# Optimization experiments

Hardware: AMD Instinct MI355X
Metric: run time of the kernel (lower is better)

Reference implementation:

```python
"""Hybrid decoder trunk: 4 pre-RMSNorm residual layers (YOCO-style dual path).

Layers 0..N_A-1 : chunked causal gMLP spatial-gating token mixer + causal ConvFFN.
After layer N_A-1: one shared K/V/forget-gate side computed from the residual stream.
Layers N_A..DEPTH-1 : forgetting attention (FoX) reading the shared K/V/forget-gate
                     cumulative sums, own query/output-gate projections, + ConvFFN.
Final RMSNorm.

Input  x: (BATCH, SEQ, D_MODEL) float32
Output  : (BATCH, SEQ, D_MODEL)
"""
import jax, jax.numpy as jnp
from jax import lax

D_MODEL = 2048
BATCH = 4
SEQ = 4096
DEPTH = 4

N_A = DEPTH // 2
N_B = DEPTH - N_A

CHUNK = 128
A_WIDTH = D_MODEL
A_GROUPS = 16
A_GROUP_DIM = A_WIDTH // A_GROUPS

N_HEADS = 16
HEAD_DIM = 128
ATT_WIDTH = N_HEADS * HEAD_DIM
Q_BLOCK = 128

FFN_DIM = 5632
CONV_W = 3

EPS = 1e-6


def rmsnorm(x, g):
    xf = x.astype(jnp.float32)
    r = lax.rsqrt(jnp.mean(xf * xf, axis=-1, keepdims=True) + EPS)
    return (xf * r).astype(x.dtype) * g


def chunked_gmlp(xn, w_in, v_norm, w_s, b_s, w_out):
    """u * (W_s v + b) with W_s a per-group causal (lower-triangular) CHUNK x CHUNK matrix."""
    B, S, _ = xn.shape
    z = jax.nn.gelu(xn @ w_in, approximate=False)
    u, v = jnp.split(z, 2, axis=-1)
    v = rmsnorm(v, v_norm)
    v = v.reshape(B, S // CHUNK, CHUNK, A_GROUPS, A_GROUP_DIM)
    causal = jnp.tril(jnp.ones((CHUNK, CHUNK), dtype=bool))
    w = jnp.where(causal[None], w_s, jnp.zeros_like(w_s))
    mixed = jnp.einsum('gts,bnsgc->bntgc', w, v) + b_s.T[:, :, None]
    gated = u * mixed.reshape(B, S, A_WIDTH)
    return gated @ w_out


def conv_ffn(xn, w_up, conv_w, conv_b, w_down):
    """up-projection -> causal depthwise conv (width 3) -> SiLU gate * value -> down."""
    S = xn.shape[1]
    h = xn @ w_up
    hp = jnp.pad(h, ((0, 0), (CONV_W - 1, 0), (0, 0)))
    h = sum(hp[:, k:k + S] * conv_w[k] for k in range(CONV_W)) + conv_b
    gate, val = jnp.split(h, 2, axis=-1)
    return (jax.nn.silu(gate) * val) @ w_down


def fox_shared_kv(h, kv_norm, w_kvf, b_f, k_norm):
    """Shared key side: keys (QK-normed), values, cumulative log forget gates."""
    B, S, _ = h.shape
    xn = rmsnorm(h, kv_norm)
    kvf = xn @ w_kvf
    k = kvf[..., :ATT_WIDTH].reshape(B, S, N_HEADS, HEAD_DIM)
    v = kvf[..., ATT_WIDTH:2 * ATT_WIDTH].reshape(B, S, N_HEADS, HEAD_DIM)
    f = kvf[..., 2 * ATT_WIDTH:] + b_f
    k = rmsnorm(k, k_norm).transpose(0, 2, 1, 3)
    v = v.transpose(0, 2, 1, 3)
    log_f = jax.nn.log_sigmoid(f.astype(jnp.float32))
    c = jnp.cumsum(log_f, axis=1).transpose(0, 2, 1)
    return k, v, c


def forgetting_attention(xn, w_qg, q_norm, w_out, k, v, c):
    """softmax(q.k/sqrt(d) + c[t] - c[s]) over s <= t, swept in 128-query blocks."""
    B, S, _ = xn.shape
    qg = xn @ w_qg
    q, g = jnp.split(qg, 2, axis=-1)
    q = rmsnorm(q.reshape(B, S, N_HEADS, HEAD_DIM), q_norm).transpose(0, 2, 1, 3)
    scale = HEAD_DIM ** -0.5
    outs = []
    for i in range(S // Q_BLOCK):
        lo, hi = i * Q_BLOCK, (i + 1) * Q_BLOCK
        qb = q[:, :, lo:hi]
        kb = k[:, :, :hi]
        vb = v[:, :, :hi]
        s = (jnp.einsum('bhqd,bhkd->bhqk', qb, kb).astype(jnp.float32) * scale
             + c[:, :, lo:hi, None] - c[:, :, None, :hi])
        mask = (lo + jnp.arange(Q_BLOCK))[:, None] >= jnp.arange(hi)[None, :]
        s = jnp.where(mask, s, -jnp.inf)
        p = jax.nn.softmax(s, axis=-1).astype(vb.dtype)
        outs.append(jnp.einsum('bhqk,bhkd->bhqd', p, vb))
    o = jnp.concatenate(outs, axis=2).transpose(0, 2, 1, 3).reshape(B, S, ATT_WIDTH)
    o = o * jax.nn.sigmoid(g)
    return o @ w_out


def setup_inputs(seed: int = 0) -> dict:
    key = jax.random.key(seed)
    ks = jax.random.split(key, 24)
    f32 = jnp.float32

    def nrm(k, shape, scale):
        return jax.random.normal(k, shape, f32) * scale

    def gain(k, shape):
        return 1.0 + 0.02 * jax.random.normal(k, shape, f32)

    return {
        "x": jax.random.normal(ks[0], (BATCH, SEQ, D_MODEL), f32),
        "a_norm": gain(ks[1], (N_A, D_MODEL)),
        "a_w_in": nrm(ks[2], (N_A, D_MODEL, 2 * A_WIDTH), D_MODEL ** -0.5),
        "a_v_norm": gain(ks[3], (N_A, A_WIDTH)),
        "a_w_s": nrm(ks[4], (N_A, A_GROUPS, CHUNK, CHUNK), 0.5 * CHUNK ** -0.5),
        "a_b_s": 1.0 + 0.1 * jax.random.normal(ks[5], (N_A, A_GROUPS, CHUNK), f32),
        "a_w_out": nrm(ks[6], (N_A, A_WIDTH, D_MODEL), A_WIDTH ** -0.5),
        "kv_norm": gain(ks[7], (D_MODEL,)),
        "w_kvf": nrm(ks[8], (D_MODEL, 2 * ATT_WIDTH + N_HEADS), D_MODEL ** -0.5),
        "b_f": jax.random.uniform(ks[9], (N_HEADS,), f32, 2.0, 5.0),
        "k_norm": gain(ks[10], (HEAD_DIM,)),
        "b_norm": gain(ks[11], (N_B, D_MODEL)),
        "b_w_qg": nrm(ks[12], (N_B, D_MODEL, 2 * ATT_WIDTH), D_MODEL ** -0.5),
        "q_norm": gain(ks[13], (N_B, HEAD_DIM)),
        "b_w_out": nrm(ks[14], (N_B, ATT_WIDTH, D_MODEL), ATT_WIDTH ** -0.5),
        "f_norm": gain(ks[15], (DEPTH, D_MODEL)),
        "f_w_up": nrm(ks[16], (DEPTH, D_MODEL, 2 * FFN_DIM), D_MODEL ** -0.5),
        "f_conv_w": jnp.zeros((DEPTH, CONV_W, 2 * FFN_DIM), f32).at[:, CONV_W - 1].set(1.0)
                    + nrm(ks[17], (DEPTH, CONV_W, 2 * FFN_DIM), 0.3),
        "f_conv_b": nrm(ks[18], (DEPTH, 2 * FFN_DIM), 0.01),
        "f_w_down": nrm(ks[19], (DEPTH, FFN_DIM, D_MODEL), FFN_DIM ** -0.5),
        "final_norm": gain(ks[20], (D_MODEL,)),
    }


def reference(x, a_norm, a_w_in, a_v_norm, a_w_s, a_b_s, a_w_out,
              kv_norm, w_kvf, b_f, k_norm,
              b_norm, b_w_qg, q_norm, b_w_out,
              f_norm, f_w_up, f_conv_w, f_conv_b, f_w_down, final_norm):
    h = x
    k_sh = v_sh = c_sh = None
    for l in range(DEPTH):
        if l < N_A:
            h = h + chunked_gmlp(rmsnorm(h, a_norm[l]), a_w_in[l], a_v_norm[l],
                                 a_w_s[l], a_b_s[l], a_w_out[l])
        else:
            j = l - N_A
            h = h + forgetting_attention(rmsnorm(h, b_norm[j]), b_w_qg[j], q_norm[j],
                                         b_w_out[j], k_sh, v_sh, c_sh)
        h = h + conv_ffn(rmsnorm(h, f_norm[l]), f_w_up[l], f_conv_w[l],
                         f_conv_b[l], f_w_down[l])
        if l == N_A - 1:
            k_sh, v_sh, c_sh = fox_shared_kv(h, kv_norm, w_kvf, b_f, k_norm)
    return rmsnorm(h, final_norm)
```

## Files before the change

kernel.hip:

```cpp
#include <hip/hip_runtime.h>
#include <hip/hip_cooperative_groups.h>
#include <hip/hip_bf16.h>
#include <cstdio>
#include <cstdint>
namespace cg = cooperative_groups;
#ifndef PROBE
#define PROBE 0
#endif
__device__ __forceinline__ int opaque_tid() { int t = threadIdx.x; asm volatile("" : "+v"(t)); return t; }
namespace pg8 {
#define PG8_LAS __attribute__((address_space(3)))
typedef unsigned short bf16_t;
typedef short bf16x8 __attribute__((ext_vector_type(8)));
typedef float f32x4 __attribute__((ext_vector_type(4)));
typedef unsigned u32x4 __attribute__((ext_vector_type(4)));
constexpr int BM = 256, BK = 64, HALF = 128, HTB = HALF * BK * 2  , STAGE_BYTES = 8 * HTB, NXCD = 8, WGM = 8;

__host__ __device__ __forceinline__ int lds_byte(int r, int c) { const int st = (r >> 4) * 2 + (c >> 5), rr = r & 15, cc = c & 31, ob = rr * 64 + cc * 2; return st * 1024 + (ob ^ (((ob >> 9) & 1) << 5)); }
__host__ __device__ __forceinline__ void stage_rc(int b, int& R, int& C) { const int st = b / 1024, sb = b % 1024, swz = sb ^ (((sb >> 9) & 1) << 5); R = (st >> 1) * 16 + swz / 64; C = (st & 1) * 32 + (swz % 64) / 2; }
__host__ __device__ __forceinline__ int perm32(int rho) { const int n = rho >> 4, i = rho & 15; return 8 * (i >> 2) + 4 * n + (i & 3); }

struct Unit { int pm, pn; };
struct Gemm { const bf16_t* A; const bf16_t* Bt; int M, N, K; };

struct StaticOrder {
    int nM, nN, nwg, G, c;
    __host__ __device__ void init(int M, int N, int G_, int c_) { nM = M / BM; nN = N / BM; nwg = nM * nN; G = G_; c = c_; }
    __host__ __device__ bool next(int i, Unit& u) const {
        const long L = (long)i * G + c; if (L >= nwg) return false;
        int wgid = (int)L; { const int q = nwg / NXCD, r = nwg % NXCD, xcd = wgid % NXCD, off = wgid / NXCD; wgid = (xcd < r ? xcd * (q + 1) : r * (q + 1) + (xcd - r) * q) + off; }
        const int nig = WGM * nN, gid = wgid / nig, fm = gid * WGM, gsz = (nM - fm) < WGM ? (nM - fm) : WGM;
// ... 7 lines not shown
typedef float f32x2 __attribute__((ext_vector_type(2)));
__device__ __forceinline__ f32x2 gelu_pk(f32x2 v) {
    const f32x2 av = __builtin_elementwise_abs(v), d = av * 0.2316418882f + 1.0f;
    f32x2 t; t.x = __builtin_amdgcn_rcpf(d.x); t.y = __builtin_amdgcn_rcpf(d.y);
    f32x2 q = t * 0.5307027145f + (-0.7265760135f); q = q * t + 0.7107068705f; q = q * t + (-0.142248368f); q = q * t + 0.127414796f; q = q * t;
    const f32x2 s = (v * v) * (-0.72134752044f);
    f32x2 e; e.x = __builtin_amdgcn_exp2f(s.x); e.y = __builtin_amdgcn_exp2f(s.y);
    const f32x2 m = v * (q * e), r = v - m;
    f32x2 o; o.x = v.x < 0.f ? m.x : r.x; o.y = v.y < 0.f ? m.y : r.y; return o;
}
constexpr float RS_INV = 1.0f / 2048.0f, RS_EPS = 1e-6f;
template <int MODE, bool RSCALE, bool HEADMAJOR = false, bool HN = false> struct EpiBf {
    static constexpr bool PERM = true, AFTER_DRAIN = false, IDEMPOTENT = true;
    bf16_t* O; int ldc; int split_pn; float* ss; const float* rs; const float* hgain; PG8_LAS float* xs;
    __device__ __forceinline__ void operator()(const f32x4 (&acc)[2][2][4][2], const Unit& u, int wr, int wc, int fr, int fq) const {
        const int row0 = u.pm * BM + wr * 64 + fr, col0 = u.pn * BM + wc * 32 + 8 * fq;
        const bool up = u.pn >= split_pn;
        float rr[2][4];
#pragma unroll
        for (int ai = 0; ai < 2; ++ai)
#pragma unroll
            for (int m = 0; m < 4; ++m) { rr[ai][m] = 1.f;
                if (RSCALE) { const f32x4* p = (const f32x4*)(rs + (size_t)(row0 + ai * HALF + m * 16) * 32 + fq * 8); const f32x4 a = p[0], b = p[1];
                    float t = ((a[0] + a[1]) + (a[2] + a[3])) + ((b[0] + b[1]) + (b[2] + b[3])); t += __shfl_xor(t, 16); t += __shfl_xor(t, 32); rr[ai][m] = 1.0f / sqrtf(t * RS_INV + RS_EPS); } }
        f32x4 hg0 = {1.f, 1.f, 1.f, 1.f}, hg1 = hg0; const bool hn = HN && u.pn < 8;
        if (HN) { if (hn) {
#pragma unroll
            for (int ai = 0; ai < 2; ++ai)
#pragma unroll
                for (int m = 0; m < 4; ++m)
#pragma unroll
                    for (int bj = 0; bj < 2; ++bj) { const f32x4 v0 = acc[ai][bj][m][0] * rr[ai][m], v1 = acc[ai][bj][m][1] * rr[ai][m];
                        float t = ((v0[0] * v0[0] + v0[1] * v0[1]) + (v0[2] * v0[2] + v0[3] * v0[3])) + ((v1[0] * v1[0] + v1[1] * v1[1]) + (v1[2] * v1[2] + v1[3] * v1[3]));
                        t += __shfl_xor(t, 16); t += __shfl_xor(t, 32);
                        if (fq == 0) xs[(ai * HALF + wr * 64 + m * 16 + fr) * 8 + bj * 4 + wc] = t; }
            asm volatile("s_waitcnt lgkmcnt(0)" ::: "memory"); __builtin_amdgcn_s_barrier(); asm volatile("" ::: "memory");
            hg0 = *(const f32x4*)(hgain + wc * 32 + 8 * fq); hg1 = *(const f32x4*)(hgain + wc * 32 + 8 * fq + 4);
        } }
#pragma unroll
        for (int ai = 0; ai < 2; ++ai)
#pragma unroll
            for (int m = 0; m < 4; ++m) { const int row = row0 + ai * HALF + m * 16; float s = 0.f; float hnr[2] = {1.f, 1.f};
                if (HN) { if (hn) { const PG8_LAS f32x4* xp = (const PG8_LAS f32x4*)(xs + (ai * HALF + wr * 64 + m * 16 + fr) * 8); const f32x4 a = xp[0], b = xp[1];
                    hnr[0] = 1.0f / sqrtf(((a[0] + a[1]) + (a[2] + a[3])) * (1.0f / 128.0f) + RS_EPS); hnr[1] = 1.0f / sqrtf(((b[0] + b[1]) + (b[2] + b[3])) * (1.0f / 128.0f) + RS_EPS); } }
                bf16_t* rowp = HEADMAJOR ? O + (u.pn >= 8 ? (size_t)16384 * 2048 : (size_t)0) + ((size_t)((row >> 12) * 16 + 2 * (u.pn & 7)) * 4096 + (row & 4095)) * 128 + wc * 32 + 8 * fq
                                         : O + (size_t)row * ldc + col0;
#pragma unroll
                for (int bj = 0; bj < 2; ++bj) { f32x4 v0 = acc[ai][bj][m][0], v1 = acc[ai][bj][m][1];
                    if (RSCALE) { v0 = v0 * rr[ai][m]; v1 = v1 * rr[ai][m]; }
                    if (HN) { if (hn) { v0 = (v0 * hnr[bj]) * hg0; v1 = (v1 * hnr[bj]) * hg1; } }
                    if (MODE == 1) { f32x2 a = gelu_pk((f32x2){v0[0], v0[1]}), b = gelu_pk((f32x2){v0[2], v0[3]}), c = gelu_pk((f32x2){v1[0], v1[1]}), d = gelu_pk((f32x2){v1[2], v1[3]});
                        v0 = (f32x4){a.x, a.y, b.x, b.y}; v1 = (f32x4){c.x, c.y, d.x, d.y};
                        s += (v0[0] * v0[0] + v0[1] * v0[1]) + (v0[2] * v0[2] + v0[3] * v0[3]) + (v1[0] * v1[0] + v1[1] * v1[1]) + (v1[2] * v1[2] + v1[3] * v1[3]); }
                    if (MODE == 2) { if (up) {
#pragma unroll
                        for (int e = 0; e < 4; ++e) { v0[e] = __builtin_amdgcn_rcpf(1.0f + __builtin_amdgcn_exp2f(-1.4426950408889634f * v0[e])); v1[e] = __builtin_amdgcn_rcpf(1.0f + __builtin_amdgcn_exp2f(-1.4426950408889634f * v1[e])); } } }
                    u32x4 w; w.x = cvt_pk_bf16(v0[0], v0[1]); w.y = cvt_pk_bf16(v0[2], v0[3]); w.z = cvt_pk_bf16(v1[0], v1[1]); w.w = cvt_pk_bf16(v1[2], v1[3]);
                    *(u32x4*)(rowp + (HEADMAJOR ? (size_t)bj * 4096 * 128 : (size_t)bj * HALF)) = w; }
                if (MODE == 1) { if (up) { s += __shfl_xor(s, 16); s += __shfl_xor(s, 32); if (fq == 0) ss[(size_t)row * 32 + (u.pn - split_pn) * 4 + wc] = s; } } }
    }
};
struct EpiRes {
    static constexpr bool PERM = true, AFTER_DRAIN = false, IDEMPOTENT = false;
    const float* base; float* out; bf16_t* hb; float* rss; int ldc;
    __device__ __forceinline__ void operator()(const f32x4 (&acc)[2][2][4][2], const Unit& u, int wr, int wc, int fr, int fq) const {
        const int row0 = u.pm * BM + wr * 64 + fr, col0 = u.pn * BM + wc * 32 + 8 * fq;
#pragma unroll
        for (int ai = 0; ai < 2; ++ai)
#pragma unroll
            for (int m = 0; m < 4; ++m) { const int row = row0 + ai * HALF + m * 16; const size_t off = (size_t)row * ldc + col0; f32x4 b[2][2]; float s = 0.f;
#pragma unroll
                for (int bj = 0; bj < 2; ++bj)
#pragma unroll
                    for (int n = 0; n < 2; ++n) b[bj][n] = *(const f32x4*)(base + off + bj * HALF + n * 4);
#pragma unroll
                for (int bj = 0; bj < 2; ++bj) { const f32x4 o0 = b[bj][0] + acc[ai][bj][m][0], o1 = b[bj][1] + acc[ai][bj][m][1];
                    *(f32x4*)(out + off + bj * HALF) = o0; *(f32x4*)(out + off + bj * HALF + 4) = o1;
                    u32x4 w; w.x = cvt_pk_bf16(o0[0], o0[1]); w.y = cvt_pk_bf16(o0[2], o0[3]); w.z = cvt_pk_bf16(o1[0], o1[1]); w.w = cvt_pk_bf16(o1[2], o1[3]);
                    *(u32x4*)(hb + off + bj * HALF) = w;
                    s += ((o0[0] * o0[0] + o0[1] * o0[1]) + (o0[2] * o0[2] + o0[3] * o0[3])) + ((o1[0] * o1[0] + o1[1] * o1[1]) + (o1[2] * o1[2] + o1[3] * o1[3])); }
                s += __shfl_xor(s, 16); s += __shfl_xor(s, 32); if (fq == 0) rss[(size_t)row * 32 + u.pn * 4 + wc] = s;
                if (m & 1) asm volatile("" ::: "memory"); }
    }
};
template <class Epi, class Sched, bool ALIGN_EPI = false, bool SP2 = false>
__device__ __forceinline__ void gemm_phase(PG8_LAS unsigned char* lds, const Gemm g, const Sched& S, const Epi& E) {
    const int tid = opaque_tid(), wid = __builtin_amdgcn_readfirstlane(tid >> 6), lane = tid & 63, wr = wid >> 2, wc = wid & 3, fr = lane & 15, fq = lane >> 4;
    const int K = g.K, nt = K / BK;
    unsigned voffA[2], voffB[2];
#pragma unroll
    for (int i = 0; i < 2; ++i) { int R, C; stage_rc(tid * 16 + i * 8192, R, C); const int Rb = Epi::PERM ? ((R & ~31) + perm32(R & 31)) : R;
        voffA[i] = (unsigned)(R * K + C) * 2u; voffB[i] = (unsigned)(Rb * K + C) * 2u; }
    const size_t kstep = (size_t)(BK * 2);
    const size_t hstep = (size_t)HALF * K * 2;
    const size_t tstep = 2 * hstep;
    const unsigned ldsw = (unsigned)wid * 1024u;
    const int aoff = lds_byte(wr * 64 + fr, fq * 8), boff = lds_byte(wc * 32 + fr, fq * 8);
#define PG8_SA(b, h) (((b) * 2 + (h)) * HTB)
#define PG8_SB(b, h) ((4 + (b) * 2 + (h)) * HTB)
#define PG8_STAGE(bufoff, gbase, voff) do { _Pragma("unroll") for (int _i = 0; _i < 2; ++_i) \
        __builtin_amdgcn_global_load_lds((const unsigned*)((const char*)(gbase) + (voff)[_i]), (PG8_LAS unsigned*)(lds + (bufoff) + ldsw + _i * 8192), 16, 0, 0); } while (0)
#define PG8_LDA(dst, b, h) do { _Pragma("unroll") for (int m = 0; m < 4; ++m) _Pragma("unroll") for (int k = 0; k < 2; ++k) dst[m][k] = *(const PG8_LAS bf16x8*)(lds + PG8_SA(b, h) + aoff + m * 2048 + k * 1024); } while (0)
#define PG8_LDB(dst, b, h) do { _Pragma("unroll") for (int n = 0; n < 2; ++n) _Pragma("unroll") for (int k = 0; k < 2; ++k) dst[n][k] = *(const PG8_LAS bf16x8*)(lds + PG8_SB(b, h) + boff + n * 2048 + k * 1024); } while (0)
#define PG8_MMA(ai, bj, At, Bt) do { __builtin_amdgcn_s_setprio(1); _Pragma("unroll") for (int m = 0; m < 4; ++m) _Pragma("unroll") for (int n = 0; n < 2; ++n) _Pragma("unroll") for (int k = 0; k < 2; ++k) \
        acc[ai][bj][m][n] = __builtin_amdgcn_mfma_f32_16x16x32_bf16(Bt[n][k], At[m][k], acc[ai][bj][m][n], 0, 0, 0); __builtin_amdgcn_s_setprio(0); } while (0)
// ... 306 lines not shown
#pragma unroll
        for (int d0 = 0; d0 < 8; ++d0) S.qr[d0] = load8<TIn>(nxt.Q + (size_t)(wid * QBLK + r32) * LDQ + d0 * 16 + hi * 8);
        S.qa = nxt.CA[nxt.P0 + wid * QBLK + r32]; }
    SBAR();
    finishSM(pA0, pA1, alA, l_reg, pa0, pa1, pa2, pa3); SBAR();
    if constexpr (F32) {
#pragma unroll
        for (int e = 8; e < 16; ++e) S.tq[e] = *(const f32x4*)QROW(e); SBAR(); }
#undef QROW
    pv_tile<0, SK>(o, vb0, pa0, pa1, pa2, pa3, ACT(even ? NT - 2 : NT - 1));
    if (even) { MASKT(pB0, pB1, NT - 1); partialSM(pB0, pB1, m_reg, mnB, alB); __syncthreads(); RESC(alB);
        finishSM(pB0, pB1, alB, l_reg, pa0, pa1, pa2, pa3); SBAR(); pv_tile<1, SK>(o, vb0, pa0, pa1, pa2, pa3, ACT(NT - 1)); }
    SBAR(); SEAM_K0();
    if (hi == 0) li_l[r32] = l_reg; asm volatile("s_waitcnt lgkmcnt(0)" ::: "memory");
    float rli[16];
#pragma unroll
    for (int r = 0; r < 16; ++r) rli[r] = __builtin_amdgcn_rcpf(li_l[crow(r, hi)]);
    TOut* Ow = cur.O + (size_t)(wid * QBLK) * LDO; const unsigned short* Gw = cur.G + (size_t)(wid * QBLK) * LDG;
#pragma unroll
    for (int r = 0; r < 16; ++r) { const int orow = crow(r, hi);
#pragma unroll
        for (int d0 = 0; d0 < 4; ++d0) { const float v = o[d0][r] * rli[r];
            if constexpr (same_t<TOut, float>::v) { Ow[(size_t)orow * LDO + d0 * 32 + r32] = v; }
            else { const float vn = __shfl_xor(v, 1);
                   if ((r32 & 1) == 0) { const unsigned g2 = *(const unsigned*)(Gw + (size_t)orow * LDG + d0 * 32 + r32);
                       *(unsigned*)(Ow + (size_t)orow * LDO + d0 * 32 + r32) = cvtpk(v * __uint_as_float(g2 << 16), vn * __uint_as_float(g2 & 0xffff0000u)); } } } }
    if constexpr (F32) {
#pragma unroll
        for (int d0 = 0; d0 < 8; ++d0) S.qr[d0] = pack8(S.tq[2 * d0], S.tq[2 * d0 + 1]); }
    __syncthreads();
#undef RESC
#undef KBASE
#undef ACT
#undef MASKT
#undef SEAM_K0
#undef HALF_STEP
}
#undef ROW
#undef VMW
#undef VMWN
#undef SLOAD_H
#undef SWRITE_HK
#undef SWRITE_HV
#undef SWRITE_H
#undef SLOAD_F
#undef SWRITE_KF
#undef SWRITE_VF
// ... 48 lines not shown
constexpr size_t WS_W_KV = WS_W_AOUT + 16 * MiB;
constexpr size_t WS_W_QG = WS_W_KV + 16 * MiB;
constexpr size_t WS_W_BOUT = WS_W_QG + 32 * MiB;
constexpr size_t WS_W_UP = WS_W_BOUT + 16 * MiB;
constexpr size_t WS_W_DN = WS_W_UP + 176 * MiB;
constexpr size_t WS_XN = WS_W_DN + 88 * MiB;
constexpr size_t WS_XN2 = WS_XN + 64 * MiB;
constexpr size_t WS_KV = WS_XN2 + 64 * MiB;
constexpr size_t WS_BIG = WS_KV + 128 * MiB;
constexpr size_t WS_ACT = WS_BIG + 352 * MiB;
constexpr size_t WS_SSP = WS_ACT + 176 * MiB;
constexpr size_t WS_END = WS_SSP + 2 * MiB;
constexpr int LDS_BYTES = 147456, MISC_OFF = LDS_BYTES - 64, XS_OFF = 131072;

typedef unsigned short bf16_t;
typedef float f32x4 __attribute__((ext_vector_type(4)));
typedef unsigned u32x4 __attribute__((ext_vector_type(4)));
typedef unsigned u32x2 __attribute__((ext_vector_type(2)));
typedef short bf16x8 __attribute__((ext_vector_type(8)));
#define LAS __attribute__((address_space(3)))
__device__ __forceinline__ unsigned pk2(float lo, float hi) { return pg8::cvt_pk_bf16(lo, hi); }
__device__ __forceinline__ float bf_lo(unsigned w) { return __uint_as_float(w << 16); }
__device__ __forceinline__ float bf_hi(unsigned w) { return __uint_as_float(w & 0xffff0000u); }
__device__ __forceinline__ float wave_sum(float v) {
#pragma unroll
    for (int o = 1; o < 64; o <<= 1) v += __shfl_xor(v, o);
    return v;
}
struct Args { const float* in[21]; float* out; unsigned char* ws; };
#define XB_TMO      128
#define XB_XCNT(j)  (256  + 64 * (j))
#define XB_XSUB(j)  (1280 + 64 * (j))
#define XB_XGEN(j)  (2304 + 64 * (j))
#define XB_TOP      3328
#define XB_TOPGEN   3392
#define XCD_BAR_WORDS 3456
#define XB_SPIN_CAP (1u << 18)

__device__ __forceinline__ unsigned xb_ld(unsigned* p)              { return __hip_atomic_load(p, __ATOMIC_RELAXED, __HIP_MEMORY_SCOPE_AGENT); }
__device__ __forceinline__ unsigned xb_add(unsigned* p, unsigned v) { return __hip_atomic_fetch_add(p, v, __ATOMIC_RELAXED, __HIP_MEMORY_SCOPE_AGENT); }
__device__ __forceinline__ unsigned xb_xcc_id() { return (unsigned)__builtin_amdgcn_s_getreg((3 << 11) | 20) & 0xFu; }
#define XB_SPIN(cond, bar) do { unsigned _sp = 0; while (cond) { __builtin_amdgcn_s_sleep(1); \
    if ((++_sp & 255u) == 0u) { if (xb_ld(&(bar)[XB_TMO])) break; if (_sp > XB_SPIN_CAP) { atomicAdd(&(bar)[XB_TMO], 1u); break; } } } } while (0)

struct XcdBarrier {
    unsigned* bar; unsigned x;
    volatile LAS unsigned* st;
};

// ... 43 lines not shown
        }
    }
    __syncthreads();
}


__device__ __forceinline__ int up_row(int n) { return n < FF ? (n >> 7) * 256 + (n & 127) : ((n - FF) >> 7) * 256 + 128 + ((n - FF) & 127); }
constexpr int TR_LDS_PER_WAVE = 64 * 65 * 4;
__device__ __forceinline__ void transpose_item(const float* W, int K, int ld, int ncols, const float* gk, bf16_t* WT, int mode, LAS float* scr, int item, int lane) {
    const int nblk = ncols / 64, kb = item / nblk, nb = item % nblk, k0 = 64 * kb, n0 = 64 * nb, kr = lane >> 4, n4 = (lane & 15) * 4;
    f32x4 v[16];
#pragma unroll
    for (int i = 0; i < 16; ++i) v[i] = *(const f32x4*)(W + (size_t)(k0 + 4 * i + kr) * ld + n0 + n4);
#pragma unroll
    for (int i = 0; i < 16; ++i) { const int kk = 4 * i + kr; const float g = gk ? gk[k0 + kk] : 1.f; LAS float* d = scr + kk * 65 + n4; d[0] = v[i].x * g; d[1] = v[i].y * g; d[2] = v[i].z * g; d[3] = v[i].w * g; }
    asm volatile("s_waitcnt lgkmcnt(0)" ::: "memory");
    const int c = lane & 7; const int r0 = mode ? up_row(n0) : n0;
#pragma unroll
    for (int j = 0; j < 8; ++j) { const int n = (lane >> 3) + 8 * j; const LAS float* p = scr + (8 * c) * 65 + n;
        u32x4 o; o.x = pk2(p[0 * 65], p[1 * 65]); o.y = pk2(p[2 * 65], p[3 * 65]); o.z = pk2(p[4 * 65], p[5 * 65]); o.w = pk2(p[6 * 65], p[7 * 65]);
        *(u32x4*)(WT + (size_t)(r0 + n) * K + k0 + 8 * c) = o; }
    asm volatile("s_waitcnt lgkmcnt(0)" ::: "memory");
}
template <bool F32OUT>
__device__ __forceinline__ void norm_rows(const float* src, const float* g, void* dst, int gw, int NGW, int lane) {
    for (int m = gw; m < MT; m += NGW) {
        const f32x4* xr = (const f32x4*)(src + (size_t)m * DM) + lane; f32x4 v[8]; float s = 0.f;
#pragma unroll
        for (int j = 0; j < 8; ++j) { v[j] = xr[64 * j]; s += (v[j].x * v[j].x + v[j].y * v[j].y) + (v[j].z * v[j].z + v[j].w * v[j].w); }
        const float r = 1.0f / sqrtf(wave_sum(s) * (1.0f / DM) + EPS);
        const f32x4* gr = (const f32x4*)g + lane;
        if constexpr (F32OUT) { f32x4* o = (f32x4*)((float*)dst + (size_t)m * DM) + lane;
#pragma unroll
            for (int j = 0; j < 8; ++j) o[64 * j] = (v[j] * r) * gr[64 * j]; }
        else { u32x2* o = (u32x2*)((bf16_t*)dst + (size_t)m * DM) + lane;
#pragma unroll
            for (int j = 0; j < 8; ++j) { const f32x4 y = (v[j] * r) * gr[64 * j]; u32x2 w; w.x = pk2(y.x, y.y); w.y = pk2(y.z, y.w); o[64 * j] = w; } }
    }
}
__device__ __forceinline__ void headnorm_rows(bf16_t* buf, int ld, const float* gain, int gw, int NGW, int lane) {
    const f32x4 g0 = *(const f32x4*)(gain + (lane & 15) * 8), g1 = *(const f32x4*)(gain + (lane & 15) * 8 + 4);
    for (int m = gw; m < MT; m += NGW) {
        u32x4* p = (u32x4*)(buf + (size_t)m * ld) + lane; u32x4 w[4];
#pragma unroll
        for (int j = 0; j < 4; ++j) w[j] = p[64 * j];
#pragma unroll
        for (int j = 0; j < 4; ++j) {
            float x[8] = {bf_lo(w[j].x), bf_hi(w[j].x), bf_lo(w[j].y), bf_hi(w[j].y), bf_lo(w[j].z), bf_hi(w[j].z), bf_lo(w[j].w), bf_hi(w[j].w)};
            float s = 0.f;
#pragma unroll
            for (int e = 0; e < 8; ++e) s += x[e] * x[e];
            s += __shfl_xor(s, 1); s += __shfl_xor(s, 2); s += __shfl_xor(s, 4); s += __shfl_xor(s, 8);
            const float r = 1.0f / sqrtf(s * (1.0f / HD) + EPS);
            u32x4 o; o.x = pk2(x[0] * r * g0.x, x[1] * r * g0.y); o.y = pk2(x[2] * r * g0.z, x[3] * r * g0.w); o.z = pk2(x[4] * r * g1.x, x[5] * r * g1.y); o.w = pk2(x[6] * r * g1.z, x[7] * r * g1.w);
            p[64 * j] = o; }
    }
}
__device__ __forceinline__ void fgate_rows(const float* h, const bf16_t* wfh, const bf16_t* wfl, const float* bf, float* logf, int gw, int NGW, int lane) {
    const int fr = lane & 15, fq = lane >> 4;
    for (int rg = gw; rg < MT / 16; rg += NGW) {
        const float* hrow = h + (size_t)(rg * 16 + fr) * DM + 8 * fq; const bf16_t* wh = wfh + fr * DM + 8 * fq; const bf16_t* wl = wfl + fr * DM + 8 * fq;
        f32x4 acc = {0.f, 0.f, 0.f, 0.f}; float ssq = 0.f;
#pragma unroll 4
        for (int ks = 0; ks < DM / 32; ++ks) {
            const f32x4 a0 = *(const f32x4*)(hrow + 32 * ks), a1 = *(const f32x4*)(hrow + 32 * ks + 4);
            ssq += (a0.x * a0.x + a0.y * a0.y) + (a0.z * a0.z + a0.w * a0.w) + (a1.x * a1.x + a1.y * a1.y) + (a1.z * a1.z + a1.w * a1.w);
            u32x4 hi; hi.x = pk2(a0.x, a0.y); hi.y = pk2(a0.z, a0.w); hi.z = pk2(a1.x, a1.y); hi.w = pk2(a1.z, a1.w);
            u32x4 lo; lo.x = pk2(a0.x - bf_lo(hi.x), a0.y - bf_hi(hi.x)); lo.y = pk2(a0.z - bf_lo(hi.y), a0.w - bf_hi(hi.y)); lo.z = pk2(a1.x - bf_lo(hi.z), a1.y - bf_hi(hi.z)); lo.w = pk2(a1.z - bf_lo(hi.w), a1.w - bf_hi(hi.w));
            const bf16x8 whv = *(const bf16x8*)(wh + 32 * ks), wlv = *(const bf16x8*)(wl + 32 * ks);
            const bf16x8 hv = __builtin_bit_cast(bf16x8, hi), lv = __builtin_bit_cast(bf16x8, lo);
            acc = __builtin_amdgcn_mfma_f32_16x16x32_bf16(whv, hv, acc, 0, 0, 0);
            acc = __builtin_amdgcn_mfma_f32_16x16x32_bf16(wlv, hv, acc, 0, 0, 0);
            acc = __builtin_amdgcn_mfma_f32_16x16x32_bf16(whv, lv, acc, 0, 0, 0);
        }
        ssq += __shfl_xor(ssq, 16); ssq += __shfl_xor(ssq, 32);
        const float r = 1.0f / sqrtf(ssq * (1.0f / DM) + EPS);
        const f32x4 b = *(const f32x4*)(bf + 4 * fq); f32x4 o;
#pragma unroll
        for (int e = 0; e < 4; ++e) { const float f = acc[e] * r + b[e]; o[e] = fminf(f, 0.f) - log1pf(expf(-fabsf(f))); }
        *(f32x4*)(logf + (size_t)(rg * 16 + fr) * 16 + 4 * fq) = o;
    }
}
__device__ __forceinline__ void scan_seq(const float* logf, unsigned long long* CA, int seq, int lane) {
    const int b = seq >> 4, hh = seq & 15;
    const float* lf = logf + ((size_t)b * SEQ + (size_t)lane * 64) * 16 + hh;
    float v[64];
#pragma unroll
    for (int i = 0; i < 64; ++i) v[i] = lf[i * 16];
#pragma unroll
    for (int i = 1; i < 64; ++i) v[i] += v[i - 1];
    const float tot = v[63]; float t = tot;
#pragma unroll
    for (int o = 1; o < 64; o <<= 1) { const float y = __shfl_up(t, o); if (lane >= o) t += y; }
    const float excl = t - tot;
    unsigned long long* out = CA + (size_t)seq * SEQ + lane * 64;
#pragma unroll
    for (int i = 0; i < 64; ++i) { const float c = (excl + v[i]) * 11.313708498984761f;
        const unsigned h1 = pk2(c, 0.f) & 0xffffu; const float r1 = c - bf_lo(h1);
        const unsigned h2 = pk2(r1, 0.f) & 0xffffu; const float r2 = r1 - bf_lo(h2);
        const unsigned h3 = pk2(r2, 0.f) & 0xffffu;
        out[i] = (unsigned long long)(h1 | (h2 << 16)) | ((unsigned long long)h3 << 32); }
}
__device__ __forceinline__ void spatial_phase(LAS unsigned char* ldsp, const bf16_t* Z, const float* ssp, const bf16_t* wsb, const float* vnorm, const float* bs, bf16_t* GATED, int wave, int lane) {
    const int fr = lane & 15, fq = lane >> 4;
    for (int item = blockIdx.x; item < (MT / CH) * NG; item += gridDim.x) {
        const int ch = item >> 4, g = item & 15, row0 = ch * CH, cw = g * 128 + wave * 16;
        LAS float* rvs = (LAS float*)ldsp;
        __syncthreads();
        { const int t_ = wave * 64 + lane; if (t_ < CH) { const f32x4* p = (const f32x4*)(ssp + (size_t)(row0 + t_) * 32); float sq = 0.f;
#pragma unroll
            for (int q = 0; q < 8; ++q) { const f32x4 v = p[q]; sq += (v.x + v.y) + (v.z + v.w); }
            rvs[t_] = 1.0f / sqrtf(sq * (1.0f / DM) + EPS); } }
        __syncthreads();
        LAS unsigned* VS = (LAS unsigned*)(ldsp + 1024);
        { const int t_ = wave * 64 + lane, srow = t_ >> 2, c0 = (t_ & 3) * 32; const float rv = rvs[srow];
          const u32x4* gp = (const u32x4*)(Z + (size_t)(row0 + srow) * 4096 + 2048 + g * 128 + c0); u32x4 q[4];
// ... 100 lines not shown
            const int e0 = i * 8, s0 = e0 & 127, t = (e0 >> 7) & 127; const f32x4 w0 = *(const f32x4*)(a_w_s + e0), w1 = *(const f32x4*)(a_w_s + e0 + 4);
            float y[8] = {w0.x, w0.y, w0.z, w0.w, w1.x, w1.y, w1.z, w1.w};
#pragma unroll
            for (int e = 0; e < 8; ++e) if (s0 + e > t) y[e] = 0.f;
            u32x4 o; o.x = pk2(y[0], y[1]); o.y = pk2(y[2], y[3]); o.z = pk2(y[4], y[5]); o.w = pk2(y[6], y[7]); *(u32x4*)(WSB + e0) = o; }
        for (int i = gt; i < 16 * DM; i += NGT) { const int n = i / DM, k = i % DM; const float w = kv_norm[k] * w_kvf[(size_t)k * 4112 + 4096 + n];
            const unsigned hi = pk2(w, 0.f) & 0xffffu; WFH[i] = (bf16_t)hi; WFL[i] = (bf16_t)(pk2(w - bf_lo(hi), 0.f) & 0xffffu); }
        LAS float* scr = (LAS float*)(ldsp + wave * TR_LDS_PER_WAVE);
        for (int it = gw; it < 48128 * (PROBE == 4 ? 2 : 1); it += NGW) {
            int r = it % 48128, K = DM, ld, ncols, mode = 0; const float* W; const float* g = nullptr; bf16_t* WT;
            if (r < 4096) { const int l = r >> 11; r &= 2047; W = a_w_in + (size_t)l * DM * 4096; g = a_norm + l * DM; WT = W_AIN + (size_t)l * 4096 * DM; ld = 4096; ncols = 4096; }
            else if ((r -= 4096) < 2048) { const int l = r >> 10; r &= 1023; W = a_w_out + (size_t)l * DM * DM; WT = W_AOUT + (size_t)l * DM * DM; ld = DM; ncols = DM; }
            else if ((r -= 2048) < 2048) { W = w_kvf; g = kv_norm; WT = W_KV; ld = 4112; ncols = 4096; }
            else if ((r -= 2048) < 4096) { const int l = r >> 11; r &= 2047; W = b_w_qg + (size_t)l * DM * 4096; g = b_norm + l * DM; WT = W_QG + (size_t)l * 4096 * DM; ld = 4096; ncols = 4096; }
            else if ((r -= 4096) < 2048) { const int l = r >> 10; r &= 1023; W = b_w_out + (size_t)l * DM * DM; WT = W_BOUT + (size_t)l * DM * DM; ld = DM; ncols = DM; }
            else if ((r -= 2048) < 22528) { const int l = r / 5632; r -= l * 5632; W = f_w_up + (size_t)l * DM * FF2; g = f_norm + l * DM; WT = W_UP + (size_t)l * FF2 * DM; ld = FF2; ncols = FF2; mode = 1; }
            else { r -= 22528; const int l = r / 2816; r -= l * 2816; W = f_w_down + (size_t)l * FF * DM; WT = W_DN + (size_t)l * DM * FF; K = FF; ld = DM; ncols = DM; }
            transpose_item(W, K, ld, ncols, g, WT, mode, scr, r, lane);
        }
        for (int m = gw; m < MT; m += NGW) {
            const f32x4* xr = (const f32x4*)(x + (size_t)m * DM) + lane; u32x2* o = (u32x2*)(HB + (size_t)m * DM) + lane; float sq = 0.f;
#pragma unroll
            for (int j = 0; j < 8; ++j) { const f32x4 v = xr[64 * j]; sq += (v.x * v.x + v.y * v.y) + (v.z * v.z + v.w * v.w); u32x2 w; w.x = pk2(v.x, v.y); w.y = pk2(v.z, v.w); o[64 * j] = w; }
            sq = wave_sum(sq); if (lane < 32) RSS[(size_t)m * 32 + lane] = lane == 0 ? sq : 0.f;
        }
    }
    GSYNC_CG();

    for (int l = 0; l < 4; ++l) {
        if (l < 2) {
            { PTRS GEMM_PHASE(EPI_A1, HB, W_AIN + (size_t)l * 4096 * DM, 4096, DM, BIG, 4096, 8, VSS, RSS, nullptr, nullptr); }
            GSYNC();
            for (int rep_ = 0; rep_ < (PROBE == 6 ? 2 : 1); ++rep_) { if (rep_) GSYNC();
            { PTRS const int lane = opaque_tid() & 63;
              spatial_phase(ldsp, BIG, VSS, WSB + (size_t)l * NG * CH * CH, a_v_norm + (size_t)l * DM, a_b_s + (size_t)l * NG * CH, ACT, wave, lane); } }
            GSYNC();
        } else {
            const int j = l - 2;
            if (j == 0) { PTRS const int lane = opaque_tid() & 63; fgate_rows(h, WFH, WFL, b_f, LOGF, gw, NGW, lane);
                          GEMM_PHASE(EPI_KV, HB, W_KV, 4096, DM, KVB, 4096, 1 << 30, nullptr, RSS, k_norm, (LAS float*)(ldsp + XS_OFF)); }
            { PTRS GEMM_PHASE(EPI_QG, HB, W_QG + (size_t)j * 4096 * DM, 4096, DM, BIG, 4096, 8, nullptr, RSS, q_norm + (size_t)j * HD, (LAS float*)(ldsp + XS_OFF)); }
            GSYNC();
            if (j == 0) { { PTRS const int lane = opaque_tid() & 63; if (blockIdx.x < 8) scan_seq(LOGF, CA, blockIdx.x * 8 + wave, lane); }
                          GSYNC(); }
            for (int rep_ = 0; rep_ < (PROBE == 2 ? 2 : 1); ++rep_) {
            { PTRS att::AttnT T{(const att::bf16*)BIG, (const att::bf16*)KVB, (const att::bf16*)(KVB + (size_t)MT * 2048), (att::bf16*)ACT, BIG + 2048, CA};
              att::attn_phase((char*)lds, T, NB, NH, SEQ); }
            GSYNC(); }
        }
        { PTRS const bf16_t* Wt = l < 2 ? W_AOUT + (size_t)l * DM * DM : W_BOUT + (size_t)(l - 2) * DM * DM;
          GEMM_PHASE(pg8::EpiRes, ACT, Wt, DM, DM, l == 0 ? x : (const float*)h, h, HB, RSS, DM); }
        GSYNC();
        { PTRS GEMM_PHASE(EPI_UP, HB, W_UP + (size_t)l * FF2 * DM, FF2, DM, BIG, FF2, 1 << 30, nullptr, RSS, nullptr, nullptr); }
        GSYNC();
#if PROBE == 1
        { PTRS GEMM_PHASE(EPI_UP, HB, W_UP + (size_t)l * FF2 * DM, FF2, DM, BIG, FF2, 1 << 30, nullptr, RSS, nullptr, nullptr); }
        GSYNC();
#endif
        { PTRS conv_phase(BIG, f_conv_w + (size_t)l * 3 * FF2, f_conv_b + (size_t)l * FF2, ACT); }
        GSYNC();
#if PROBE == 3
        { PTRS conv_phase(BIG, f_conv_w + (size_t)l * 3 * FF2, f_conv_b + (size_t)l * FF2, ACT); }
        GSYNC();
#endif
        { PTRS GEMM_PHASE(pg8::EpiRes, ACT, W_DN + (size_t)l * DM * FF, DM, FF, h, h, HB, RSS, DM); }
        GSYNC();
    }
#if PROBE == 7
    for (int rep_ = 0; rep_ < 20; ++rep_) GSYNC();
#endif
    { PTRS const int lane = opaque_tid() & 63; norm_rows<true>(h, final_norm, h, gw, NGW, lane); }
}

extern "C" void kernel_launch(void* const* d_in, const int* in_sizes, int n_in, void* d_out, int out_size, void* d_ws, size_t ws_size, hipStream_t stream) {
    static int grid = 0;
    if (grid == 0) {
        if (n_in != 21 || out_size != MT * DM || ws_size < WS_END) { fprintf(stderr, "kernel_launch: unexpected shapes (n_in %d out %d ws %zu, need ws >= %zu)\n", n_in, out_size, ws_size, (size_t)WS_END); grid = -1; return; }
        int dev = 0, cus = 0, per_cu = 0;
        (void)hipGetDevice(&dev); (void)hipDeviceGetAttribute(&cus, hipDeviceAttributeMultiprocessorCount, dev);
        (void)hipFuncSetAttribute((const void*)fwd_megakernel, hipFuncAttributeMaxDynamicSharedMemorySize, LDS_BYTES);
        (void)hipOccupancyMaxActiveBlocksPerMultiprocessor(&per_cu, (const void*)fwd_megakernel, NTHREADS, LDS_BYTES);
        if (per_cu < 1) { fprintf(stderr, "kernel_launch: occupancy query says %d blocks per CU\n", per_cu); per_cu = 1; }
        grid = cus * 1;
        (void)hipGetLastError();
    }
    if (grid < 0) return;
    (void)hipMemsetAsync((char*)d_ws + WS_BAR, 0, BAR_ZERO_BYTES, stream);
    Args a{};
    for (int i = 0; i < 21; ++i) a.in[i] = (const float*)d_in[i];
    a.out = (float*)d_out; a.ws = (unsigned char*)d_ws;
    void* args[] = {&a};
    hipError_t e = hipLaunchCooperativeKernel((const void*)fwd_megakernel, dim3(grid), dim3(NTHREADS), args, LDS_BYTES, stream);
    if (e != hipSuccess) fprintf(stderr, "cooperative launch failed: %s (grid %d)\n", hipGetErrorString(e), grid);
}
// ... 1 lines not shown
```

Baseline: 8.160 ms.

## Keep residual stream in bf16 only, drop fp32 residual traffic and hi/lo split

The residual epilogue now reads and writes only the bf16 copy of the hidden state instead of an fp32 base and output. The final norm and forget-gate projection reuse the bf16 stream and the precomputed row sums of squares. The forget gate also drops one of its three split-precision MFMAs. Cross-lane shuffles are replaced with ds_bpermute and DPP moves, and the epilogue loads are software-pipelined. This cuts fp32 memory traffic, but accumulating the residual in bf16 over all layers loses precision.

```diff
diff --git a/kernel.hip b/kernel.hip
--- a/kernel.hip
+++ b/kernel.hip
@@ -7,6 +7,7 @@
 #ifndef PROBE
 #define PROBE 0
 #endif
+__device__ __forceinline__ float lane_read(float v, int src_lane) { return __builtin_bit_cast(float, __builtin_amdgcn_ds_bpermute(src_lane << 2, __builtin_bit_cast(int, v))); }
 __device__ __forceinline__ int opaque_tid() { int t = threadIdx.x; asm volatile("" : "+v"(t)); return t; }
 namespace pg8 {
 #define PG8_LAS __attribute__((address_space(3)))
@@ -60,7 +61,7 @@
 #pragma unroll
             for (int m = 0; m < 4; ++m) { rr[ai][m] = 1.f;
                 if (RSCALE) { const f32x4* p = (const f32x4*)(rs + (size_t)(row0 + ai * HALF + m * 16) * 32 + fq * 8); const f32x4 a = p[0], b = p[1];
-                    float t = ((a[0] + a[1]) + (a[2] + a[3])) + ((b[0] + b[1]) + (b[2] + b[3])); t += __shfl_xor(t, 16); t += __shfl_xor(t, 32); rr[ai][m] = 1.0f / sqrtf(t * RS_INV + RS_EPS); } }
+                    float t = ((a[0] + a[1]) + (a[2] + a[3])) + ((b[0] + b[1]) + (b[2] + b[3])); t += lane_read(t, (fq * 16 + fr) ^ 16); t += lane_read(t, (fq * 16 + fr) ^ 32); rr[ai][m] = 1.0f / sqrtf(t * RS_INV + RS_EPS); } }
         f32x4 hg0 = {1.f, 1.f, 1.f, 1.f}, hg1 = hg0; const bool hn = HN && u.pn < 8;
         if (HN) { if (hn) {
 #pragma unroll
@@ -70,7 +71,7 @@
 #pragma unroll
                     for (int bj = 0; bj < 2; ++bj) { const f32x4 v0 = acc[ai][bj][m][0] * rr[ai][m], v1 = acc[ai][bj][m][1] * rr[ai][m];
                         float t = ((v0[0] * v0[0] + v0[1] * v0[1]) + (v0[2] * v0[2] + v0[3] * v0[3])) + ((v1[0] * v1[0] + v1[1] * v1[1]) + (v1[2] * v1[2] + v1[3] * v1[3]));
-                        t += __shfl_xor(t, 16); t += __shfl_xor(t, 32);
+                        t += lane_read(t, (fq * 16 + fr) ^ 16); t += lane_read(t, (fq * 16 + fr) ^ 32);
                         if (fq == 0) xs[(ai * HALF + wr * 64 + m * 16 + fr) * 8 + bj * 4 + wc] = t; }
             asm volatile("s_waitcnt lgkmcnt(0)" ::: "memory"); __builtin_amdgcn_s_barrier(); asm volatile("" ::: "memory");
             hg0 = *(const f32x4*)(hgain + wc * 32 + 8 * fq); hg1 = *(const f32x4*)(hgain + wc * 32 + 8 * fq + 4);
@@ -95,30 +96,40 @@
                         for (int e = 0; e < 4; ++e) { v0[e] = __builtin_amdgcn_rcpf(1.0f + __builtin_amdgcn_exp2f(-1.4426950408889634f * v0[e])); v1[e] = __builtin_amdgcn_rcpf(1.0f + __builtin_amdgcn_exp2f(-1.4426950408889634f * v1[e])); } } }
                     u32x4 w; w.x = cvt_pk_bf16(v0[0], v0[1]); w.y = cvt_pk_bf16(v0[2], v0[3]); w.z = cvt_pk_bf16(v1[0], v1[1]); w.w = cvt_pk_bf16(v1[2], v1[3]);
                     *(u32x4*)(rowp + (HEADMAJOR ? (size_t)bj * 4096 * 128 : (size_t)bj * HALF)) = w; }
-                if (MODE == 1) { if (up) { s += __shfl_xor(s, 16); s += __shfl_xor(s, 32); if (fq == 0) ss[(size_t)row * 32 + (u.pn - split_pn) * 4 + wc] = s; } } }
+                if (MODE == 1) { if (up) { s += lane_read(s, (fq * 16 + fr) ^ 16); s += lane_read(s, (fq * 16 + fr) ^ 32); if (fq == 0) ss[(size_t)row * 32 + (u.pn - split_pn) * 4 + wc] = s; } } }
     }
 };
 struct EpiRes {
     static constexpr bool PERM = true, AFTER_DRAIN = false, IDEMPOTENT = false;
-    const float* base; float* out; bf16_t* hb; float* rss; int ldc;
+    bf16_t* hb; float* rss; int ldc;
     __device__ __forceinline__ void operator()(const f32x4 (&acc)[2][2][4][2], const Unit& u, int wr, int wc, int fr, int fq) const {
         const int row0 = u.pm * BM + wr * 64 + fr, col0 = u.pn * BM + wc * 32 + 8 * fq;
-#pragma unroll
-        for (int ai = 0; ai < 2; ++ai)
-#pragma unroll
-            for (int m = 0; m < 4; ++m) { const int row = row0 + ai * HALF + m * 16; const size_t off = (size_t)row * ldc + col0; f32x4 b[2][2]; float s = 0.f;
-#pragma unroll
-                for (int bj = 0; bj < 2; ++bj)
-#pragma unroll
-                    for (int n = 0; n < 2; ++n) b[bj][n] = *(const f32x4*)(base + off + bj * HALF + n * 4);
-#pragma unroll
-                for (int bj = 0; bj < 2; ++bj) { const f32x4 o0 = b[bj][0] + acc[ai][bj][m][0], o1 = b[bj][1] + acc[ai][bj][m][1];
-                    *(f32x4*)(out + off + bj * HALF) = o0; *(f32x4*)(out + off + bj * HALF + 4) = o1;
+        u32x4 bn[2][2];
+#pragma unroll
+        for (int mm = 0; mm < 2; ++mm)
+#pragma unroll
+            for (int bj = 0; bj < 2; ++bj) bn[mm][bj] = *(const u32x4*)(hb + (size_t)(row0 + mm * 16) * ldc + col0 + bj * HALF);
+#pragma unroll
+        for (int c = 0; c < 4; ++c) { const int ai = c >> 1; u32x4 b[2][2];
+#pragma unroll
+            for (int mm = 0; mm < 2; ++mm)
+#pragma unroll
+                for (int bj = 0; bj < 2; ++bj) b[mm][bj] = bn[mm][bj];
+            if (c < 3) { const int c1 = c + 1, ai1 = c1 >> 1;
+#pragma unroll
+                for (int mm = 0; mm < 2; ++mm)
+#pragma unroll
+                    for (int bj = 0; bj < 2; ++bj) bn[mm][bj] = *(const u32x4*)(hb + (size_t)(row0 + ai1 * HALF + (2 * (c1 & 1) + mm) * 16) * ldc + col0 + bj * HALF); }
+#pragma unroll
+            for (int mm = 0; mm < 2; ++mm) { const int m = 2 * (c & 1) + mm; const int row = row0 + ai * HALF + m * 16; const size_t off = (size_t)row * ldc + col0; float s = 0.f;
+#pragma unroll
+                for (int bj = 0; bj < 2; ++bj) { const u32x4 q = b[mm][bj];
+                    const f32x4 o0 = (f32x4){__uint_as_float(q.x << 16), __uint_as_float(q.x & 0xffff0000u), __uint_as_float(q.y << 16), __uint_as_float(q.y & 0xffff0000u)} + acc[ai][bj][m][0];
+                    const f32x4 o1 = (f32x4){__uint_as_float(q.z << 16), __uint_as_float(q.z & 0xffff0000u), __uint_as_float(q.w << 16), __uint_as_float(q.w & 0xffff0000u)} + acc[ai][bj][m][1];
                     u32x4 w; w.x = cvt_pk_bf16(o0[0], o0[1]); w.y = cvt_pk_bf16(o0[2], o0[3]); w.z = cvt_pk_bf16(o1[0], o1[1]); w.w = cvt_pk_bf16(o1[2], o1[3]);
                     *(u32x4*)(hb + off + bj * HALF) = w;
                     s += ((o0[0] * o0[0] + o0[1] * o0[1]) + (o0[2] * o0[2] + o0[3] * o0[3])) + ((o1[0] * o1[0] + o1[1] * o1[1]) + (o1[2] * o1[2] + o1[3] * o1[3])); }
-                s += __shfl_xor(s, 16); s += __shfl_xor(s, 32); if (fq == 0) rss[(size_t)row * 32 + u.pn * 4 + wc] = s;
-                if (m & 1) asm volatile("" ::: "memory"); }
+                s += lane_read(s, (fq * 16 + fr) ^ 16); s += lane_read(s, (fq * 16 + fr) ^ 32); if (fq == 0) rss[(size_t)row * 32 + u.pn * 4 + wc] = s; } }
     }
 };
 template <class Epi, class Sched, bool ALIGN_EPI = false, bool SP2 = false>
@@ -471,7 +482,7 @@
 #pragma unroll
         for (int d0 = 0; d0 < 4; ++d0) { const float v = o[d0][r] * rli[r];
             if constexpr (same_t<TOut, float>::v) { Ow[(size_t)orow * LDO + d0 * 32 + r32] = v; }
-            else { const float vn = __shfl_xor(v, 1);
+            else { const float vn = __builtin_bit_cast(float, __builtin_amdgcn_mov_dpp(__builtin_bit_cast(int, v), 0xB1, 0xf, 0xf, true));
                    if ((r32 & 1) == 0) { const unsigned g2 = *(const unsigned*)(Gw + (size_t)orow * LDG + d0 * 32 + r32);
                        *(unsigned*)(Ow + (size_t)orow * LDO + d0 * 32 + r32) = cvtpk(v * __uint_as_float(g2 << 16), vn * __uint_as_float(g2 & 0xffff0000u)); } } } }
     if constexpr (F32) {
@@ -566,9 +577,9 @@
 __device__ __forceinline__ unsigned pk2(float lo, float hi) { return pg8::cvt_pk_bf16(lo, hi); }
 __device__ __forceinline__ float bf_lo(unsigned w) { return __uint_as_float(w << 16); }
 __device__ __forceinline__ float bf_hi(unsigned w) { return __uint_as_float(w & 0xffff0000u); }
-__device__ __forceinline__ float wave_sum(float v) {
-#pragma unroll
-    for (int o = 1; o < 64; o <<= 1) v += __shfl_xor(v, o);
+__device__ __forceinline__ float wave_sum(float v, int lane) {
+#pragma unroll
+    for (int o = 1; o < 64; o <<= 1) v += lane_read(v, lane ^ o);
     return v;
 }
 struct Args { const float* in[21]; float* out; unsigned char* ws; };
@@ -658,58 +669,19 @@
         *(u32x4*)(WT + (size_t)(r0 + n) * K + k0 + 8 * c) = o; }
     asm volatile("s_waitcnt lgkmcnt(0)" ::: "memory");
 }
-template <bool F32OUT>
-__device__ __forceinline__ void norm_rows(const float* src, const float* g, void* dst, int gw, int NGW, int lane) {
-    for (int m = gw; m < MT; m += NGW) {
-        const f32x4* xr = (const f32x4*)(src + (size_t)m * DM) + lane; f32x4 v[8]; float s = 0.f;
-#pragma unroll
-        for (int j = 0; j < 8; ++j) { v[j] = xr[64 * j]; s += (v[j].x * v[j].x + v[j].y * v[j].y) + (v[j].z * v[j].z + v[j].w * v[j].w); }
-        const float r = 1.0f / sqrtf(wave_sum(s) * (1.0f / DM) + EPS);
-        const f32x4* gr = (const f32x4*)g + lane;
-        if constexpr (F32OUT) { f32x4* o = (f32x4*)((float*)dst + (size_t)m * DM) + lane;
-#pragma unroll
-            for (int j = 0; j < 8; ++j) o[64 * j] = (v[j] * r) * gr[64 * j]; }
-        else { u32x2* o = (u32x2*)((bf16_t*)dst + (size_t)m * DM) + lane;
-#pragma unroll
-            for (int j = 0; j < 8; ++j) { const f32x4 y = (v[j] * r) * gr[64 * j]; u32x2 w; w.x = pk2(y.x, y.y); w.y = pk2(y.z, y.w); o[64 * j] = w; } }
-    }
-}
-__device__ __forceinline__ void headnorm_rows(bf16_t* buf, int ld, const float* gain, int gw, int NGW, int lane) {
-    const f32x4 g0 = *(const f32x4*)(gain + (lane & 15) * 8), g1 = *(const f32x4*)(gain + (lane & 15) * 8 + 4);
-    for (int m = gw; m < MT; m += NGW) {
-        u32x4* p = (u32x4*)(buf + (size_t)m * ld) + lane; u32x4 w[4];
-#pragma unroll
-        for (int j = 0; j < 4; ++j) w[j] = p[64 * j];
-#pragma unroll
-        for (int j = 0; j < 4; ++j) {
-            float x[8] = {bf_lo(w[j].x), bf_hi(w[j].x), bf_lo(w[j].y), bf_hi(w[j].y), bf_lo(w[j].z), bf_hi(w[j].z), bf_lo(w[j].w), bf_hi(w[j].w)};
-            float s = 0.f;
-#pragma unroll
-            for (int e = 0; e < 8; ++e) s += x[e] * x[e];
-            s += __shfl_xor(s, 1); s += __shfl_xor(s, 2); s += __shfl_xor(s, 4); s += __shfl_xor(s, 8);
-            const float r = 1.0f / sqrtf(s * (1.0f / HD) + EPS);
-            u32x4 o; o.x = pk2(x[0] * r * g0.x, x[1] * r * g0.y); o.y = pk2(x[2] * r * g0.z, x[3] * r * g0.w); o.z = pk2(x[4] * r * g1.x, x[5] * r * g1.y); o.w = pk2(x[6] * r * g1.z, x[7] * r * g1.w);
-            p[64 * j] = o; }
-    }
-}
-__device__ __forceinline__ void fgate_rows(const float* h, const bf16_t* wfh, const bf16_t* wfl, const float* bf, float* logf, int gw, int NGW, int lane) {
+__device__ __forceinline__ void fgate_rows(const bf16_t* hb, const float* rss, const bf16_t* wfh, const bf16_t* wfl, const float* bf, float* logf, int gw, int NGW, int lane) {
     const int fr = lane & 15, fq = lane >> 4;
     for (int rg = gw; rg < MT / 16; rg += NGW) {
-        const float* hrow = h + (size_t)(rg * 16 + fr) * DM + 8 * fq; const bf16_t* wh = wfh + fr * DM + 8 * fq; const bf16_t* wl = wfl + fr * DM + 8 * fq;
-        f32x4 acc = {0.f, 0.f, 0.f, 0.f}; float ssq = 0.f;
+        const bf16_t* hrow = hb + (size_t)(rg * 16 + fr) * DM + 8 * fq; const bf16_t* wh = wfh + fr * DM + 8 * fq; const bf16_t* wl = wfl + fr * DM + 8 * fq;
+        const f32x4* rp = (const f32x4*)(rss + (size_t)(rg * 16 + fr) * 32 + fq * 8); const f32x4 ra = rp[0], rb = rp[1];
+        float ssq = ((ra[0] + ra[1]) + (ra[2] + ra[3])) + ((rb[0] + rb[1]) + (rb[2] + rb[3])); ssq += lane_read(ssq, lane ^ 16); ssq += lane_read(ssq, lane ^ 32);
+        f32x4 acc = {0.f, 0.f, 0.f, 0.f};
 #pragma unroll 4
         for (int ks = 0; ks < DM / 32; ++ks) {
-            const f32x4 a0 = *(const f32x4*)(hrow + 32 * ks), a1 = *(const f32x4*)(hrow + 32 * ks + 4);
-            ssq += (a0.x * a0.x + a0.y * a0.y) + (a0.z * a0.z + a0.w * a0.w) + (a1.x * a1.x + a1.y * a1.y) + (a1.z * a1.z + a1.w * a1.w);
-            u32x4 hi; hi.x = pk2(a0.x, a0.y); hi.y = pk2(a0.z, a0.w); hi.z = pk2(a1.x, a1.y); hi.w = pk2(a1.z, a1.w);
-            u32x4 lo; lo.x = pk2(a0.x - bf_lo(hi.x), a0.y - bf_hi(hi.x)); lo.y = pk2(a0.z - bf_lo(hi.y), a0.w - bf_hi(hi.y)); lo.z = pk2(a1.x - bf_lo(hi.z), a1.y - bf_hi(hi.z)); lo.w = pk2(a1.z - bf_lo(hi.w), a1.w - bf_hi(hi.w));
-            const bf16x8 whv = *(const bf16x8*)(wh + 32 * ks), wlv = *(const bf16x8*)(wl + 32 * ks);
-            const bf16x8 hv = __builtin_bit_cast(bf16x8, hi), lv = __builtin_bit_cast(bf16x8, lo);
+            const bf16x8 hv = *(const bf16x8*)(hrow + 32 * ks), whv = *(const bf16x8*)(wh + 32 * ks), wlv = *(const bf16x8*)(wl + 32 * ks);
             acc = __builtin_amdgcn_mfma_f32_16x16x32_bf16(whv, hv, acc, 0, 0, 0);
             acc = __builtin_amdgcn_mfma_f32_16x16x32_bf16(wlv, hv, acc, 0, 0, 0);
-            acc = __builtin_amdgcn_mfma_f32_16x16x32_bf16(whv, lv, acc, 0, 0, 0);
         }
-        ssq += __shfl_xor(ssq, 16); ssq += __shfl_xor(ssq, 32);
         const float r = 1.0f / sqrtf(ssq * (1.0f / DM) + EPS);
         const f32x4 b = *(const f32x4*)(bf + 4 * fq); f32x4 o;
 #pragma unroll
@@ -727,7 +699,7 @@
     for (int i = 1; i < 64; ++i) v[i] += v[i - 1];
     const float tot = v[63]; float t = tot;
 #pragma unroll
-    for (int o = 1; o < 64; o <<= 1) { const float y = __shfl_up(t, o); if (lane >= o) t += y; }
+    for (int o = 1; o < 64; o <<= 1) { const float y = lane_read(t, lane >= o ? lane - o : lane); if (lane >= o) t += y; }
     const float excl = t - tot;
     unsigned long long* out = CA + (size_t)seq * SEQ + lane * 64;
 #pragma unroll
@@ -874,23 +846,24 @@
             const f32x4* xr = (const f32x4*)(x + (size_t)m * DM) + lane; u32x2* o = (u32x2*)(HB + (size_t)m * DM) + lane; float sq = 0.f;
 #pragma unroll
             for (int j = 0; j < 8; ++j) { const f32x4 v = xr[64 * j]; sq += (v.x * v.x + v.y * v.y) + (v.z * v.z + v.w * v.w); u32x2 w; w.x = pk2(v.x, v.y); w.y = pk2(v.z, v.w); o[64 * j] = w; }
-            sq = wave_sum(sq); if (lane < 32) RSS[(size_t)m * 32 + lane] = lane == 0 ? sq : 0.f;
+            sq = wave_sum(sq, lane); if (lane < 32) RSS[(size_t)m * 32 + lane] = lane == 0 ? sq : 0.f;
         }
     }
     GSYNC_CG();
 
     for (int l = 0; l < 4; ++l) {
         if (l < 2) {
+            for (int rep_ = 0; rep_ < (PROBE == 10 ? 2 : 1); ++rep_) {
             { PTRS GEMM_PHASE(EPI_A1, HB, W_AIN + (size_t)l * 4096 * DM, 4096, DM, BIG, 4096, 8, VSS, RSS, nullptr, nullptr); }
-            GSYNC();
+            GSYNC(); }
             for (int rep_ = 0; rep_ < (PROBE == 6 ? 2 : 1); ++rep_) { if (rep_) GSYNC();
             { PTRS const int lane = opaque_tid() & 63;
               spatial_phase(ldsp, BIG, VSS, WSB + (size_t)l * NG * CH * CH, a_v_norm + (size_t)l * DM, a_b_s + (size_t)l * NG * CH, ACT, wave, lane); } }
             GSYNC();
         } else {
             const int j = l - 2;
-            if (j == 0) { PTRS const int lane = opaque_tid() & 63; fgate_rows(h, WFH, WFL, b_f, LOGF, gw, NGW, lane);
-                          GEMM_PHASE(EPI_KV, HB, W_KV, 4096, DM, KVB, 4096, 1 << 30, nullptr, RSS, k_norm, (LAS float*)(ldsp + XS_OFF)); }
+            if (j == 0) { { PTRS const int lane = opaque_tid() & 63; fgate_rows(HB, RSS, WFH, WFL, b_f, LOGF, gw, NGW, lane); }
+                          PTRS GEMM_PHASE(EPI_KV, HB, W_KV, 4096, DM, KVB, 4096, 1 << 30, nullptr, RSS, k_norm, (LAS float*)(ldsp + XS_OFF)); }
             { PTRS GEMM_PHASE(EPI_QG, HB, W_QG + (size_t)j * 4096 * DM, 4096, DM, BIG, 4096, 8, nullptr, RSS, q_norm + (size_t)j * HD, (LAS float*)(ldsp + XS_OFF)); }
             GSYNC();
             if (j == 0) { { PTRS const int lane = opaque_tid() & 63; if (blockIdx.x < 8) scan_seq(LOGF, CA, blockIdx.x * 8 + wave, lane); }
@@ -901,7 +874,8 @@
             GSYNC(); }
         }
         { PTRS const bf16_t* Wt = l < 2 ? W_AOUT + (size_t)l * DM * DM : W_BOUT + (size_t)(l - 2) * DM * DM;
-          GEMM_PHASE(pg8::EpiRes, ACT, Wt, DM, DM, l == 0 ? x : (const float*)h, h, HB, RSS, DM); }
+          GEMM_PHASE(pg8::EpiRes, ACT, Wt, DM, DM, HB, RSS, DM);
+        }
         GSYNC();
         { PTRS GEMM_PHASE(EPI_UP, HB, W_UP + (size_t)l * FF2 * DM, FF2, DM, BIG, FF2, 1 << 30, nullptr, RSS, nullptr, nullptr); }
         GSYNC();
@@ -915,13 +889,21 @@
         { PTRS conv_phase(BIG, f_conv_w + (size_t)l * 3 * FF2, f_conv_b + (size_t)l * FF2, ACT); }
         GSYNC();
 #endif
-        { PTRS GEMM_PHASE(pg8::EpiRes, ACT, W_DN + (size_t)l * DM * FF, DM, FF, h, h, HB, RSS, DM); }
+        { PTRS GEMM_PHASE(pg8::EpiRes, ACT, W_DN + (size_t)l * DM * FF, DM, FF, HB, RSS, DM);
+        }
         GSYNC();
     }
 #if PROBE == 7
     for (int rep_ = 0; rep_ < 20; ++rep_) GSYNC();
 #endif
-    { PTRS const int lane = opaque_tid() & 63; norm_rows<true>(h, final_norm, h, gw, NGW, lane); }
+    { PTRS const int lane = opaque_tid() & 63;
+      for (int m = gw; m < MT; m += NGW) {
+          const float part = lane < 32 ? RSS[(size_t)m * 32 + lane] : 0.f; const float r = 1.0f / sqrtf(wave_sum(part, lane) * (1.0f / DM) + EPS);
+          const u32x4* p = (const u32x4*)(HB + (size_t)m * DM) + lane; float* orow = h + (size_t)m * DM;
+#pragma unroll
+          for (int j = 0; j < 4; ++j) { const u32x4 w = p[64 * j]; const int c = (64 * j + lane) * 8; const f32x4 g0 = *(const f32x4*)(final_norm + c), g1 = *(const f32x4*)(final_norm + c + 4);
+              f32x4 o0 = {bf_lo(w.x) * r * g0[0], bf_hi(w.x) * r * g0[1], bf_lo(w.y) * r * g0[2], bf_hi(w.y) * r * g0[3]}, o1 = {bf_lo(w.z) * r * g1[0], bf_hi(w.z) * r * g1[1], bf_lo(w.w) * r * g1[2], bf_hi(w.w) * r * g1[3]};
+              *(f32x4*)(orow + c) = o0; *(f32x4*)(orow + c + 4) = o1; } } }
 }
 
 extern "C" void kernel_launch(void* const* d_in, const int* in_sizes, int n_in, void* d_out, int out_size, void* d_ws, size_t ws_size, hipStream_t stream) {
```

After: 7.746 ms. -5.1%, faster.
